# Kernel tuning notes

Hardware: AMD Instinct MI355X
Metric: run time of the kernel (lower is better)

Reference implementation:

```python
"""Hybrid streaming encoder step, YOCO-style dual path.

Layers 0..N_A-1: RMSNorm -> multi-scale retention (RetNet, chunkwise-recurrent, per-token causal) -> residual,
                 RMSNorm -> SwiGLU -> residual.
After layer N_A-1 the residual stream is RMSNorm-ed once and projected to ONE shared K/V (grouped, 4 kv heads)
and per-head log-forget values log f = log_sigmoid(w_f.x + b_f).
Layers N_A..DEPTH-1: RMSNorm -> query proj -> forgetting attention (FoX) over the shared K/V with logit bias
                 F[t]-F[s] (F = cumsum log f), per-token causal, 128-query blocks -> residual; RMSNorm -> SwiGLU -> residual.
Final RMSNorm.

Inputs:
  x_prompt   (BATCH, SEQ, D_MODEL)        first SEQ frames of BATCH new streams (positions 0..SEQ-1)
  x_sample   (DEC_BATCH, DEC_SEQ, D_MODEL) next frames of running streams (positions PAST_LEN..)
  state_ret  (N_A, DEC_BATCH, RET_HEADS, RET_DK, RET_DV)   retention state per A layer
  cache_k    (DEC_BATCH, PAST_LEN, FOX_KV_HEADS, FOX_HD)   shared keys
  cache_v    (DEC_BATCH, PAST_LEN, FOX_KV_HEADS, FOX_HD)   shared values
  cache_logf (DEC_BATCH, PAST_LEN, FOX_HEADS)              shared per-row log-forget values
  then weights.
Output tuple:
  (y_prompt (BATCH,SEQ,D), y_sample (DEC_BATCH,DEC_SEQ,D),
   ret_state_prompt (N_A,BATCH,H,DK,DV), k_prompt (BATCH,SEQ,KVH,HD), v_prompt (BATCH,SEQ,KVH,HD),
   logf_prompt (BATCH,SEQ,FOX_HEADS),
   ret_state_sample (N_A,DEC_BATCH,H,DK,DV), k_sample (DEC_BATCH,DEC_SEQ,KVH,HD), v_sample (DEC_BATCH,DEC_SEQ,KVH,HD),
   logf_sample (DEC_BATCH,DEC_SEQ,FOX_HEADS))
"""
import jax, jax.numpy as jnp
from jax import lax

D_MODEL = 2048
BATCH = 4
SEQ = 8192
DEPTH = 2
DEC_BATCH = 8
DEC_SEQ = 32
PAST_LEN = 1024

CHUNK = 64
N_A = DEPTH // 2
N_B = DEPTH - N_A
RET_HEADS = 8
RET_DK = D_MODEL // RET_HEADS
RET_DV = 2 * D_MODEL // RET_HEADS
RET_QK = RET_HEADS * RET_DK
RET_V = RET_HEADS * RET_DV
ROPE_BASE = 10000.0
FOX_HEADS = 16
FOX_HD = D_MODEL // FOX_HEADS
FOX_KV_HEADS = 4
FOX_GROUP = FOX_HEADS // FOX_KV_HEADS
Q_BLOCK = 128
D_FF = -(-8 * D_MODEL // (3 * 256)) * 256
NORM_EPS = 1e-6
GN_EPS = 1e-5


F32 = jnp.float32


def _rmsnorm(x, g):
    x32 = x.astype(F32)
    y = x32 * lax.rsqrt(jnp.mean(x32 * x32, axis=-1, keepdims=True) + NORM_EPS)
    return (y * g.astype(F32)).astype(x.dtype)


def _swiglu(xn, wg, wu, wd):
    return (jax.nn.silu(xn @ wg) * (xn @ wu)) @ wd


def _rope(x, pos):
    half = x.shape[-1] // 2
    inv = ROPE_BASE ** (-jnp.arange(half, dtype=F32) / half)
    ang = pos.astype(F32)[:, None] * inv[None, :]
    cos = jnp.cos(ang)[None, :, None, :]
    sin = jnp.sin(ang)[None, :, None, :]
    x1, x2 = x[..., :half], x[..., half:]
    return jnp.concatenate([x1 * cos - x2 * sin, x1 * sin + x2 * cos], axis=-1)


def _log_gamma():
    return jnp.log(1.0 - jnp.exp2(-5.0 - jnp.arange(RET_HEADS, dtype=F32)))


def _ret_chunk(S, q, k, v, lg):
    c = q.shape[1]
    idx = jnp.arange(c, dtype=F32)
    diff = idx[:, None] - idx[None, :]
    dmask = jnp.where(diff >= 0, jnp.exp(lg[:, None, None] * jnp.maximum(diff, 0.0)), 0.0)
    scores = jnp.einsum('blhd,bmhd->bhlm', q, k) * dmask[None]
    inner = jnp.einsum('bhlm,bmhe->blhe', scores, v)
    cross = jnp.einsum('blhd,bhde->blhe', q, S) * jnp.exp(lg[None, :] * (idx[:, None] + 1.0))[None, :, :, None]
    kw = jnp.exp(lg[None, :] * (c - 1.0 - idx)[:, None])
    S_new = jnp.exp(lg * c)[None, :, None, None] * S + jnp.einsum('blhd,blhe->bhde', k * kw[None, :, :, None], v)
    return S_new, inner + cross


def _retention(xn, S0, pos, w_in, w_o):
    B, L, _ = xn.shape
    proj = xn @ w_in
    q, k, v, g = jnp.split(proj, [RET_QK, 2 * RET_QK, 2 * RET_QK + RET_V], axis=-1)
    q = _rope(q.reshape(B, L, RET_HEADS, RET_DK).astype(F32), pos)
    k = _rope(k.reshape(B, L, RET_HEADS, RET_DK).astype(F32), pos) * (RET_DK ** -0.5)
    v = v.reshape(B, L, RET_HEADS, RET_DV).astype(F32)
    c = min(CHUNK, L)
    n = L // c
    def to_chunks(t):
        return t.reshape(B, n, c, *t.shape[2:]).swapaxes(0, 1)
    lg = _log_gamma()
    S_fin, o = lax.scan(lambda S, xs: _ret_chunk(S, xs[0], xs[1], xs[2], lg), S0.astype(F32),
                        (to_chunks(q), to_chunks(k), to_chunks(v)))
    o = o.swapaxes(0, 1).reshape(B, L, RET_HEADS, RET_DV)
    mu = jnp.mean(o, axis=-1, keepdims=True)
    var = jnp.mean(jnp.square(o - mu), axis=-1, keepdims=True)
    o = (o - mu) * lax.rsqrt(var + GN_EPS)
    o = o.reshape(B, L, RET_V) * jax.nn.silu(g.astype(F32))
    return o.astype(xn.dtype) @ w_o, S_fin


def _shared_kv(h, norm_kv, w_k, w_v, w_f, b_f):
    B, L, _ = h.shape
    hn = _rmsnorm(h, norm_kv)
    k = (hn @ w_k).reshape(B, L, FOX_KV_HEADS, FOX_HD)
    v = (hn @ w_v).reshape(B, L, FOX_KV_HEADS, FOX_HD)
    logf = jax.nn.log_sigmoid((hn @ w_f).astype(F32) + b_f.astype(F32))
    return k, v, logf


def _fox_block(q, fq, qpos, k, v, fk, kpos):
    s = jnp.einsum('bqkgd,bskd->bkgqs', q, k).astype(F32) * (FOX_HD ** -0.5)
    s = s + jnp.transpose(fq, (0, 2, 3, 1))[..., None] - jnp.transpose(fk, (0, 2, 3, 1))[..., None, :]
    mask = kpos[None, :] <= qpos[:, None]
    p = jax.nn.softmax(jnp.where(mask, s, -jnp.inf), axis=-1)
    return jnp.einsum('bkgqs,bskd->bqkgd', p.astype(v.dtype), v)


def _fox(xn, k, v, F, q_start, w_q, w_o):
    B, Lq, _ = xn.shape
    Lk = k.shape[1]
    q = (xn @ w_q).reshape(B, Lq, FOX_KV_HEADS, FOX_GROUP, FOX_HD)
    Fk = F.reshape(B, Lk, FOX_KV_HEADS, FOX_GROUP)
    Fq = Fk[:, q_start:]
    kpos = jnp.arange(Lk)
    qpos = q_start + jnp.arange(Lq)
    qblk = min(Q_BLOCK, Lq)
    nb = Lq // qblk
    def blocks(t):
        return t.reshape(B, nb, qblk, *t.shape[2:]).swapaxes(0, 1)
    o = lax.map(lambda a: _fox_block(a[0], a[1], a[2], k, v, Fk, kpos),
                (blocks(q), blocks(Fq), qpos.reshape(nb, qblk)))
    o = o.swapaxes(0, 1).reshape(B, Lq, FOX_HEADS * FOX_HD)
    return o @ w_o


def setup_inputs(seed: int = 0) -> dict:
    key = jax.random.key(seed)
    ks = jax.random.split(key, 24)
    def w(k, shape, fan_in):
        return jax.random.normal(k, shape, F32) * (fan_in ** -0.5)
    def gain(k, shape):
        return 1.0 + 0.02 * jax.random.normal(k, shape, F32)
    return {
        'x_prompt': jax.random.normal(ks[0], (BATCH, SEQ, D_MODEL), F32),
        'x_sample': jax.random.normal(ks[1], (DEC_BATCH, DEC_SEQ, D_MODEL), F32),
        'state_ret': 0.5 * jax.random.normal(ks[2], (N_A, DEC_BATCH, RET_HEADS, RET_DK, RET_DV), F32),
        'cache_k': jax.random.normal(ks[3], (DEC_BATCH, PAST_LEN, FOX_KV_HEADS, FOX_HD), F32),
        'cache_v': jax.random.normal(ks[4], (DEC_BATCH, PAST_LEN, FOX_KV_HEADS, FOX_HD), F32),
        'cache_logf': jax.nn.log_sigmoid(4.0 + jax.random.normal(ks[5], (DEC_BATCH, PAST_LEN, FOX_HEADS), F32)),
        'norm_mix': gain(ks[6], (DEPTH, D_MODEL)),
        'norm_ffn': gain(ks[7], (DEPTH, D_MODEL)),
        'norm_kv': gain(ks[8], (D_MODEL,)),
        'norm_final': gain(ks[9], (D_MODEL,)),
        'w_ret_in': w(ks[10], (N_A, D_MODEL, 2 * RET_QK + 2 * RET_V), D_MODEL),
        'w_ret_o': w(ks[11], (N_A, RET_V, D_MODEL), RET_V),
        'w_kv_k': w(ks[12], (D_MODEL, FOX_KV_HEADS * FOX_HD), D_MODEL),
        'w_kv_v': w(ks[13], (D_MODEL, FOX_KV_HEADS * FOX_HD), D_MODEL),
        'w_kv_f': w(ks[14], (D_MODEL, FOX_HEADS), D_MODEL),
        'b_kv_f': jnp.linspace(1.0, 6.0, FOX_HEADS, dtype=F32) + 0.1 * jax.random.normal(ks[15], (FOX_HEADS,), F32),
        'w_fox_q': w(ks[16], (N_B, D_MODEL, FOX_HEADS * FOX_HD), D_MODEL),
        'w_fox_o': w(ks[17], (N_B, FOX_HEADS * FOX_HD, D_MODEL), FOX_HEADS * FOX_HD),
        'w_ffn_gate': w(ks[18], (DEPTH, D_MODEL, D_FF), D_MODEL),
        'w_ffn_up': w(ks[19], (DEPTH, D_MODEL, D_FF), D_MODEL),
        'w_ffn_down': w(ks[20], (DEPTH, D_FF, D_MODEL), D_FF),
    }


def reference(x_prompt, x_sample, state_ret, cache_k, cache_v, cache_logf, norm_mix, norm_ffn, norm_kv,
              norm_final, w_ret_in, w_ret_o, w_kv_k, w_kv_v, w_kv_f, b_kv_f, w_fox_q, w_fox_o,
              w_ffn_gate, w_ffn_up, w_ffn_down):
    Bp, Lp, _ = x_prompt.shape
    Ls = x_sample.shape[1]
    past = cache_k.shape[1]
    pos_p = jnp.arange(Lp)
    pos_s = past + jnp.arange(Ls)
    hp, hs = x_prompt, x_sample
    S_p_list, S_s_list = [], []
    for layer in range(DEPTH):
        if layer < N_A:
            S0p = jnp.zeros((Bp, RET_HEADS, RET_DK, RET_DV), F32)
            yp, Sp = _retention(_rmsnorm(hp, norm_mix[layer]), S0p, pos_p, w_ret_in[layer], w_ret_o[layer])
            ys, Ss = _retention(_rmsnorm(hs, norm_mix[layer]), state_ret[layer], pos_s, w_ret_in[layer], w_ret_o[layer])
            S_p_list.append(Sp)
            S_s_list.append(Ss)
        else:
            if layer == N_A:
                k_p, v_p, lf_p = _shared_kv(hp, norm_kv, w_kv_k, w_kv_v, w_kv_f, b_kv_f)
                k_s, v_s, lf_s = _shared_kv(hs, norm_kv, w_kv_k, w_kv_v, w_kv_f, b_kv_f)
                F_p = jnp.cumsum(lf_p, axis=1)
                k_all = jnp.concatenate([cache_k.astype(k_s.dtype), k_s], axis=1)
                v_all = jnp.concatenate([cache_v.astype(v_s.dtype), v_s], axis=1)
                F_s = jnp.cumsum(jnp.concatenate([cache_logf.astype(F32), lf_s], axis=1), axis=1)
            j = layer - N_A
            yp = _fox(_rmsnorm(hp, norm_mix[layer]), k_p, v_p, F_p, 0, w_fox_q[j], w_fox_o[j])
            ys = _fox(_rmsnorm(hs, norm_mix[layer]), k_all, v_all, F_s, past, w_fox_q[j], w_fox_o[j])
        hp = hp + yp
        hs = hs + ys
        hp = hp + _swiglu(_rmsnorm(hp, norm_ffn[layer]), w_ffn_gate[layer], w_ffn_up[layer], w_ffn_down[layer])
        hs = hs + _swiglu(_rmsnorm(hs, norm_ffn[layer]), w_ffn_gate[layer], w_ffn_up[layer], w_ffn_down[layer])
    y_prompt = _rmsnorm(hp, norm_final)
    y_sample = _rmsnorm(hs, norm_final)
    ret_state_prompt = jnp.stack(S_p_list, axis=0)
    ret_state_sample = jnp.stack(S_s_list, axis=0)
    return (y_prompt, y_sample, ret_state_prompt, k_p, v_p, lf_p, ret_state_sample, k_s, v_s, lf_s)
```

## Files before the change

### kernel.hip

```cpp
#include <hip/hip_runtime.h>
#include <hip/hip_cooperative_groups.h>
#include <cstdio>
#include <cstdint>
namespace cg = cooperative_groups;
__device__ __forceinline__ int opaque_tid() { int t = threadIdx.x; asm volatile("" : "+v"(t)); return t; }
namespace pg8 {
#define PG8_LAS __attribute__((address_space(3)))
typedef unsigned short bf16_t;
typedef short bf16x8 __attribute__((ext_vector_type(8)));
typedef float f32x4 __attribute__((ext_vector_type(4)));
typedef unsigned u32x4 __attribute__((ext_vector_type(4)));
constexpr int BM = 256, BK = 64, HALF = 128, HTB = HALF * BK * 2  , STAGE_BYTES = 8 * HTB, NXCD = 8, WGM = 8;

__host__ __device__ __forceinline__ int lds_byte(int r, int c) { const int st = (r >> 4) * 2 + (c >> 5), rr = r & 15, cc = c & 31, ob = rr * 64 + cc * 2; return st * 1024 + (ob ^ (((ob >> 9) & 1) << 5)); }
__host__ __device__ __forceinline__ void stage_rc(int b, int& R, int& C) { const int st = b / 1024, sb = b % 1024, swz = sb ^ (((sb >> 9) & 1) << 5); R = (st >> 1) * 16 + swz / 64; C = (st & 1) * 32 + (swz % 64) / 2; }
__host__ __device__ __forceinline__ int perm32(int rho) { const int n = rho >> 4, i = rho & 15; return 8 * (i >> 2) + 4 * n + (i & 3); }

struct Unit { int pm, pn; };
struct Gemm { const bf16_t* A; const bf16_t* Bt; int M, N, K, lda; };

struct StaticOrder {
    int nM, nN, nwg, G, c;
    __host__ __device__ void init(int M, int N, int G_, int c_) { nM = M / BM; nN = N / BM; nwg = nM * nN; G = G_; c = c_; }
    __host__ __device__ bool next(int i, Unit& u) const {
// ... 577 lines not shown
constexpr int NWAVES = 8, LDS_BYTES = 149504;

struct Params { const float* in[21]; float* out; unsigned char* ws; };

__device__ __forceinline__ float wave_sum(float v) {
#pragma unroll
    for (int o = 1; o < 64; o <<= 1) v += __shfl_xor(v, o);
    return v;
}
__device__ __forceinline__ float bf2f(unsigned short b) { return __uint_as_float(((unsigned)b) << 16); }
__device__ __forceinline__ unsigned pk2(float lo, float hi) { return pg8::cvt_pk_bf16(lo, hi); }

__device__ __forceinline__ void transpose_item(const float* W, int K, int N, bf16_t* WT, int k0, int n0, int drow0, LAS float* scr, int lane, const float* gain = nullptr) {
#pragma unroll 8
    for (int i = 0; i < 32; ++i) { const int kk = 2 * i + (lane >> 5); scr[kk * 33 + (lane & 31)] = W[(size_t)(k0 + kk) * N + n0 + (lane & 31)] * (gain ? gain[k0 + kk] : 1.f); }
    asm volatile("s_waitcnt lgkmcnt(0)" ::: "memory");
    const int c = lane & 7;
#pragma unroll
    for (int j = 0; j < 4; ++j) { const int n = (lane >> 3) + 8 * j; const LAS float* s = scr + (8 * c) * 33 + n;
        u32x4 o; o.x = pk2(s[0 * 33], s[1 * 33]); o.y = pk2(s[2 * 33], s[3 * 33]); o.z = pk2(s[4 * 33], s[5 * 33]); o.w = pk2(s[6 * 33], s[7 * 33]);
        *(u32x4*)(WT + (size_t)(drow0 + n) * K + k0 + 8 * c) = o; }
    asm volatile("s_waitcnt lgkmcnt(0)" ::: "memory");
}
__device__ __forceinline__ void tr_plain(const float* W, int K, int N, bf16_t* WT, int row_off, LAS float* scr, int item, int lane, const float* gain = nullptr) {
    const int nblk = N / 32, kb = item / nblk, nb = item % nblk; transpose_item(W, K, N, WT, 64 * kb, 32 * nb, row_off + 32 * nb, scr, lane, gain);
}
__device__ __forceinline__ void tr_gu(const float* W, bf16_t* WT, int up, LAS float* scr, int item, int lane, const float* gain) {
    const int nblk = DFF / 32, kb = item / nblk, nb = item % nblk, n0 = 32 * nb; transpose_item(W, DM, DFF, WT, 64 * kb, n0, (n0 >> 7) * 256 + up * 128 + (n0 & 127), scr, lane, gain);
}
template <int MODE  >
__device__ __forceinline__ void rms_row(const float* xrow, const float* g1, bf16_t* o1, const float* g2, bf16_t* o2, float* of, int lane) {
    const f32x4* xr = (const f32x4*)xrow + lane;
    f32x4 v[8]; float s = 0.f;
#pragma unroll
    for (int j = 0; j < 8; ++j) { v[j] = xr[64 * j]; s += (v[j].x * v[j].x + v[j].y * v[j].y) + (v[j].z * v[j].z + v[j].w * v[j].w); }
    const float rs = 1.0f / sqrtf(wave_sum(s) * (1.f / DM) + 1e-6f);
#pragma unroll
    for (int j = 0; j < 8; ++j) { const f32x4 ga = ((const f32x4*)g1)[64 * j + lane]; const f32x4 y = v[j] * rs;
        if (MODE == 2) { ((f32x4*)of)[64 * j + lane] = y * ga; }
        else { u32x2 w; w.x = pk2(y.x * ga.x, y.y * ga.y); w.y = pk2(y.z * ga.z, y.w * ga.w); ((u32x2*)o1)[64 * j + lane] = w;
            if (MODE == 1) { const f32x4 gb = ((const f32x4*)g2)[64 * j + lane]; u32x2 w2; w2.x = pk2(y.x * gb.x, y.y * gb.y); w2.y = pk2(y.z * gb.z, y.w * gb.w); ((u32x2*)o2)[64 * j + lane] = w2; } } }
}

namespace ret {
constexpr int QOFF = 0, KOFF = 33792, STOFF = 67584, VOFF = 101376, POFF = 110592, RS = 528, VS = 144;
typedef short v4i16_t __attribute__((ext_vector_type(4)));
__device__ __forceinline__ bf16x8 frag_rm(const LAS char* base, int stride, int i0, int k0, int fr, int fq) { return *(const LAS bf16x8*)(base + (i0 + fr) * stride + (k0 + 8 * fq) * 2); }
__device__ __forceinline__ s16x4 tr4(const LAS char* p) { return __builtin_bit_cast(s16x4, __builtin_amdgcn_ds_read_tr16_b64_v4i16((LAS v4i16_t*)p)); }
__device__ __forceinline__ bf16x8 frag_tr(const LAS char* base, int stride, int k0, int i0, int fr, int fq) {
    const LAS char* p = base + (k0 + 8 * fq + (fr >> 2)) * stride + (i0 + 4 * (fr & 3)) * 2;
    const s16x4 a = tr4(p), b = tr4(p + 4 * stride);
    return (bf16x8){a[0], a[1], a[2], a[3], b[0], b[1], b[2], b[3]};
}
#define MFMA16(X, Y, C) __builtin_amdgcn_mfma_f32_16x16x32_bf16(X, Y, C, 0, 0, 0)
__device__ __forceinline__ void ret_item(LAS char* lds, const bf16_t* pin, bf16_t* pout  , int nchunks, int c, int h, int es, const float* S0, float* Sout) {
    const int tid = opaque_tid(), wid = __builtin_amdgcn_readfirstlane(tid >> 6), lane = tid & 63, fr = lane & 15, fq = lane >> 4, lt = wid >> 1, half = wid & 1;
    const float lg2 = __log2f(1.0f - exp2f(-5.0f - (float)h)), gam = exp2f(lg2), gc1 = exp2f(lg2 * (float)(c - 1));
    f32x4 accT[8];
    const int eT = 16 * lt + fr;
#pragma unroll
    for (int i = 0; i < 8; ++i) { const int d0 = 16 * (8 * half + i) + 4 * fq;
#pragma unroll
        for (int r = 0; r < 4; ++r) accT[i][r] = S0 ? S0[(size_t)(d0 + r) * 512 + es * 64 + eT] : 0.f;
        u32x2 w; w.x = pk2(accT[i][0], accT[i][1]); w.y = pk2(accT[i][2], accT[i][3]); *(LAS u32x2*)(lds + STOFF + eT * RS + d0 * 2) = w; }
    u32x4 rq[4], rk[4], rv;
    const bf16_t* gq = pin + h * 256; const bf16_t* gk = pin + 2048 + h * 256; const bf16_t* gv = pin + 4096 + h * 512 + es * 64;
#define RET_LOAD(n) do { _Pragma("unroll") for (int i = 0; i < 4; ++i) { const int p = tid + 512 * i, row = p >> 5, ch = p & 31; const size_t go = (size_t)((n) * 64 + row) * NPROJ + ch * 8; \
            if (row < c) { rq[i] = *(const u32x4*)(gq + go); rk[i] = *(const u32x4*)(gk + go); } else { rq[i] = (u32x4){0u, 0u, 0u, 0u}; rk[i] = (u32x4){0u, 0u, 0u, 0u}; } } \
        { const int row = tid >> 3, ch = tid & 7; if (row < c) rv = *(const u32x4*)(gv + (size_t)((n) * 64 + row) * NPROJ + ch * 8); else rv = (u32x4){0u, 0u, 0u, 0u}; } } while (0)
    RET_LOAD(0);
    for (int n = 0; n < nchunks; ++n) {
#pragma unroll
        for (int i = 0; i < 4; ++i) { const int p = tid + 512 * i, row = p >> 5, ch = p & 31; *(LAS u32x4*)(lds + QOFF + row * RS + ch * 16) = rq[i]; *(LAS u32x4*)(lds + KOFF + row * RS + ch * 16) = rk[i]; }
        *(LAS u32x4*)(lds + VOFF + (tid >> 3) * VS + (tid & 7) * 16) = rv;
        if (n + 1 < nchunks) RET_LOAD(n + 1);
        __syncthreads();
        f32x4 accS[2], accC[2];
#pragma unroll
        for (int j = 0; j < 2; ++j) { accS[j] = (f32x4){0.f, 0.f, 0.f, 0.f}; accC[j] = (f32x4){0.f, 0.f, 0.f, 0.f}; }
#pragma unroll
        for (int ks = 0; ks < 8; ++ks) { const int k0 = 32 * ks;
            const bf16x8 yq = frag_rm(lds + QOFF, RS, 16 * lt, k0, fr, fq);
#pragma unroll
            for (int j = 0; j < 2; ++j) { const bf16x8 xk = frag_rm(lds + KOFF, RS, 16 * (2 * half + j), k0, fr, fq); accS[j] = MFMA16(xk, yq, accS[j]); }
#pragma unroll
            for (int j = 0; j < 2; ++j) { const bf16x8 xs = frag_rm(lds + STOFF, RS, 16 * (2 * half + j), k0, fr, fq); accC[j] = MFMA16(xs, yq, accC[j]); } }
        const int lrow = 16 * lt + fr;
#pragma unroll
        for (int j = 0; j < 2; ++j) { const int m0 = 16 * (2 * half + j) + 4 * fq; f32x4 s = accS[j];
#pragma unroll
            for (int r = 0; r < 4; ++r) s[r] = (m0 + r <= lrow) ? s[r] : 0.f;
            u32x2 w; w.x = pk2(s[0], s[1]); w.y = pk2(s[2], s[3]); *(LAS u32x2*)(lds + POFF + lrow * VS + m0 * 2) = w; }
        __syncthreads();
        f32x4 accO[2];
#pragma unroll
        for (int j = 0; j < 2; ++j) accO[j] = accC[j] * gam;
#pragma unroll
        for (int ks = 0; ks < 2; ++ks) { const int k0 = 32 * ks;
            const bf16x8 yp = frag_rm(lds + POFF, VS, 16 * lt, k0, fr, fq);
#pragma unroll
            for (int j = 0; j < 2; ++j) { const bf16x8 xv = frag_tr(lds + VOFF, VS, k0, 16 * (2 * half + j), fr, fq); accO[j] = MFMA16(xv, yp, accO[j]); } }
        if (lrow < c) {
#pragma unroll
            for (int j = 0; j < 2; ++j) { u32x2 w; w.x = pk2(accO[j][0], accO[j][1]); w.y = pk2(accO[j][2], accO[j][3]);
                *(u32x2*)(pout + (size_t)(n * 64 + lrow) * 4096 + h * 512 + es * 64 + 16 * (2 * half + j) + 4 * fq) = w; } }
#pragma unroll
        for (int i = 0; i < 8; ++i) accT[i] = accT[i] * gam;
#pragma unroll
        for (int ks = 0; ks < 2; ++ks) { const int k0 = 32 * ks;
            const bf16x8 yv = frag_tr(lds + VOFF, VS, k0, 16 * lt, fr, fq);
#pragma unroll
            for (int i = 0; i < 8; ++i) { const bf16x8 xk = frag_tr(lds + KOFF, RS, k0, 16 * (8 * half + i), fr, fq); accT[i] = MFMA16(xk, yv, accT[i]); } }
#pragma unroll
        for (int i = 0; i < 8; ++i) { accT[i] = accT[i] * gc1; const int d0 = 16 * (8 * half + i) + 4 * fq;
            u32x2 w; w.x = pk2(accT[i][0], accT[i][1]); w.y = pk2(accT[i][2], accT[i][3]); *(LAS u32x2*)(lds + STOFF + eT * RS + d0 * 2) = w; }
        __syncthreads();
    }
#undef RET_LOAD
#pragma unroll
    for (int i = 0; i < 8; ++i) { const int d0 = 16 * (8 * half + i) + 4 * fq;
#pragma unroll
        for (int r = 0; r < 4; ++r) Sout[(size_t)(d0 + r) * 512 + es * 64 + eT] = accT[i][r]; }
}
}
__device__ __forceinline__ void sample_attn(LAS char* lds, const bf16_t* QBp, const bf16_t* KALL, const bf16_t* VALL, const float* FS, bf16_t* AO) {
    const int tid = opaque_tid(), wid = __builtin_amdgcn_readfirstlane(tid >> 6), lane = tid & 63;
    LAS float* qf = (LAS float*)(lds + wid * 5120); LAS float* pf = qf + 128;
    const int gw = blockIdx.x * NWAVES + wid, NGW = gridDim.x * NWAVES;
    for (int item = gw; item < 8 * 16 * 32; item += NGW) {
        const int b = item >> 9, h = (item >> 5) & 15, qi = item & 31, kvh = h >> 2, qpos = PASTL + qi, row = TP + b * 32 + qi;
        const bf16_t* q = QBp + (size_t)row * DM + h * 128;
        qf[lane] = bf2f(q[lane]); qf[lane + 64] = bf2f(q[lane + 64]);
        asm volatile("s_waitcnt lgkmcnt(0)" ::: "memory");
        const float* F = FS + (size_t)(b * 16 + h) * LKS; const float Fq = F[qpos];
        const bf16_t* Kb = KALL + (size_t)b * LKS * 512 + kvh * 128; const bf16_t* Vb = VALL + (size_t)b * LKS * 512 + kvh * 128;
        float sc[17]; float mx = -1e30f;
#pragma unroll
        for (int t = 0; t < 17; ++t) { const int j = lane + 64 * t; float s = -__builtin_inff();
            if (j <= qpos) { const u32x4* kr = (const u32x4*)(Kb + (size_t)j * 512); float a = 0.f;
#pragma unroll 4
                for (int c8 = 0; c8 < 16; ++c8) { const u32x4 kv = kr[c8]; const LAS f32x4* qq = (const LAS f32x4*)(qf + 8 * c8); const f32x4 q0 = qq[0], q1 = qq[1];
                    a += __uint_as_float(kv.x << 16) * q0.x + __uint_as_float(kv.x & 0xffff0000u) * q0.y + __uint_as_float(kv.y << 16) * q0.z + __uint_as_float(kv.y & 0xffff0000u) * q0.w
                       + __uint_as_float(kv.z << 16) * q1.x + __uint_as_float(kv.z & 0xffff0000u) * q1.y + __uint_as_float(kv.w << 16) * q1.z + __uint_as_float(kv.w & 0xffff0000u) * q1.w; }
                s = a * 0.08838834764831845f + (Fq - F[j]); }
            sc[t] = s; mx = fmaxf(mx, s); }
#pragma unroll
        for (int o = 1; o < 64; o <<= 1) mx = fmaxf(mx, __shfl_xor(mx, o));
        float sum = 0.f;
#pragma unroll
        for (int t = 0; t < 17; ++t) { const float p = __expf(sc[t] - mx); sum += p; pf[lane + 64 * t] = p; }
        sum = wave_sum(sum);
        asm volatile("s_waitcnt lgkmcnt(0)" ::: "memory");
        float o0 = 0.f, o1 = 0.f;
        for (int j = 0; j <= qpos; ++j) { const float p = pf[j]; const unsigned vv = *(const unsigned*)(Vb + (size_t)j * 512 + 2 * lane);
            o0 += p * __uint_as_float(vv << 16); o1 += p * __uint_as_float(vv & 0xffff0000u); }
        const float inv = 1.0f / sum;
        *(unsigned*)(AO + (size_t)row * DM + h * 128 + 2 * lane) = pk2(o0 * inv, o1 * inv);
        asm volatile("s_waitcnt lgkmcnt(0)" ::: "memory");
    }
}

#define KARG(i) ((unsigned char*)(((const volatile __attribute__((address_space(4))) unsigned long long*)__builtin_amdgcn_kernarg_segment_ptr())[i]))
#define INF(i) ((const float*)KARG(i))
#define OUTP ((float*)KARG(21))
#define WSP (KARG(22))
#define BIGP (KARG(22) + WS_BIG)
#define PH_IDS const int tid = opaque_tid(), lane = tid & 63, wave = __builtin_amdgcn_readfirstlane(tid >> 6); const int G = gridDim.x, gw = blockIdx.x * NWAVES + wave, NGW = G * NWAVES; const size_t gt = (size_t)blockIdx.x * 512 + tid, NGT = (size_t)G * 512; (void)lane; (void)gw; (void)NGW; (void)gt; (void)NGT

__device__ __forceinline__ void ph_prologue(LAS unsigned char* lds) {
    PH_IDS; unsigned char* ws = WSP;
    bf16_t* WIN = (bf16_t*)(ws + WS_WIN); bf16_t* WRO = (bf16_t*)(ws + WS_WRO); bf16_t* WGU0 = (bf16_t*)(ws + WS_WGU0); bf16_t* WGU1 = (bf16_t*)(ws + WS_WGU1);
    bf16_t* WDN0 = (bf16_t*)(ws + WS_WDN0); bf16_t* WDN1 = (bf16_t*)(ws + WS_WDN1); bf16_t* WO = (bf16_t*)(ws + WS_WO); bf16_t* WKVF = (bf16_t*)(ws + WS_WKVF);
    LAS float* scr = (LAS float*)(lds + wave * 16384);
    constexpr int I0 = 32 * 384, I1 = 64 * 64, IG = 32 * 176, ID = 88 * 64, IQ = 32 * 64, IK = 32 * 16;
    constexpr int NIT = I0 + I1 + 4 * IG + 2 * ID + 2 * IQ + 2 * IK;
    for (int it = gw; it < NIT; it += NGW) { int r = it;
        if (r < I0) { tr_plain(INF(10), DM, NPROJ, WIN, 0, scr, r, lane); continue; } r -= I0;
        if (r < I1) { tr_plain(INF(11), 4096, DM, WRO, 0, scr, r, lane); continue; } r -= I1;
        if (r < IG) { tr_gu(INF(18), WGU0, 0, scr, r, lane, INF(7)); continue; } r -= IG;
        if (r < IG) { tr_gu(INF(19), WGU0, 1, scr, r, lane, INF(7)); continue; } r -= IG;
        if (r < IG) { tr_gu(INF(18) + (size_t)DM * DFF, WGU1, 0, scr, r, lane, INF(7) + DM); continue; } r -= IG;
        if (r < IG) { tr_gu(INF(19) + (size_t)DM * DFF, WGU1, 1, scr, r, lane, INF(7) + DM); continue; } r -= IG;
        if (r < ID) { tr_plain(INF(20), DFF, DM, WDN0, 0, scr, r, lane); continue; } r -= ID;
        if (r < ID) { tr_plain(INF(20) + (size_t)DFF * DM, DFF, DM, WDN1, 0, scr, r, lane); continue; } r -= ID;
        if (r < IQ) { tr_plain(INF(16), DM, DM, WKVF, 1280, scr, r, lane, INF(6) + DM); continue; } r -= IQ;
        if (r < IQ) { tr_plain(INF(17), DM, DM, WO, 0, scr, r, lane); continue; } r -= IQ;
        if (r < IK) { tr_plain(INF(12), DM, 512, WKVF, 0, scr, r, lane, INF(8)); continue; } r -= IK;
        tr_plain(INF(13), DM, 512, WKVF, 512, scr, r, lane, INF(8));
    }
    { const float* wf = INF(14); const float* nkv = INF(8);
      for (size_t i = gt; i < (size_t)256 * DM; i += NGT) { const int r = (int)(i >> 11), k = (int)(i & 2047); WKVF[(size_t)(1024 + r) * DM + k] = r < 16 ? (bf16_t)(pk2(wf[k * 16 + r] * nkv[k], 0.f) & 0xffffu) : (bf16_t)0; }
      float* ssq = (float*)(ws + WS_SSQ); for (size_t i = gt; i < (size_t)3 * TALL; i += NGT) ssq[i] = 0.f; }
    { float* COS = (float*)(ws + WS_COS); float* SIN = (float*)(ws + WS_SIN);
      for (size_t i = gt; i < (size_t)SEQ * 128; i += NGT) { const int pos = (int)(i >> 7), d = (int)(i & 127);
        const float inv = exp2f(-(float)d * (13.287712379549449f / 128.f));
        const double rev = (double)pos * (double)inv * 0.15915494309189535; const float fr = (float)(rev - __builtin_floor(rev));
        COS[i] = __builtin_amdgcn_cosf(fr); SIN[i] = __builtin_amdgcn_sinf(fr); } }
    { const float* x_p = INF(0); const float* x_s = INF(1); const float* nm = INF(6); bf16_t* XN0 = (bf16_t*)OUTP;
      for (int m = gw; m < TALL; m += NGW) rms_row<0>(m < TP ? x_p + (size_t)m * DM : x_s + (size_t)(m - TP) * DM, nm, XN0 + (size_t)m * DM, nullptr, nullptr, nullptr, lane); }
}
__device__ __forceinline__ void ph_retin(LAS unsigned char* lds) {
    unsigned char* ws = WSP;
    pg8::Gemm g{(const bf16_t*)OUTP, (const bf16_t*)(ws + WS_WIN), TALL, NPROJ, DM, DM}; pg8::StaticOrder S; S.init(TALL, NPROJ, (int)gridDim.x, (int)blockIdx.x);
    pg8::EpiRetIn E{(bf16_t*)(ws + WS_BIG), (const float*)(ws + WS_COS), (const float*)(ws + WS_SIN)};
    pg8::gemm_phase<pg8::EpiRetIn, pg8::StaticOrder, true, true>(lds, g, S, E);
}
__device__ __forceinline__ void ph_retention(LAS unsigned char* lds) {
    const int G = gridDim.x;
    for (int it = blockIdx.x; it < 256; it += G) { const int bh = (it & 7) * 4 + (it >> 6), es = (it >> 3) & 7, b = bh >> 3, h = bh & 7;
        ret::ret_item((LAS char*)lds, (const bf16_t*)BIGP + (size_t)b * SEQ * NPROJ, (bf16_t*)OUTP + (size_t)b * SEQ * 4096, 128, 64, h, es, nullptr, OUTP + OUT_SP + (size_t)(b * 8 + h) * 256 * 512); }
    for (int it = blockIdx.x; it < 512; it += G) { const int bh = (it & 7) * 8 + (it >> 6), es = (it >> 3) & 7, b = bh >> 3, h = bh & 7;
        ret::ret_item((LAS char*)lds, (const bf16_t*)BIGP + (size_t)(TP + b * 32) * NPROJ, (bf16_t*)OUTP + (size_t)(TP + b * 32) * 4096, 1, 32, h, es, INF(2) + (size_t)(b * 8 + h) * 256 * 512, OUTP + OUT_SS + (size_t)(b * 8 + h) * 256 * 512); }
}
__device__ __forceinline__ void ph_groupnorm() {
    PH_IDS; bf16_t* PROJ = (bf16_t*)BIGP; const bf16_t* OB = (const bf16_t*)OUTP;
    for (int it = gw; it < TALL * 8; it += NGW) { const int row = it >> 3, h = it & 7;
        bf16_t* op = PROJ + (size_t)row * NPROJ + 4096 + h * 512 + lane * 8; const u32x4 ov = *(const u32x4*)(OB + (size_t)row * 4096 + h * 512 + lane * 8), gv = *(const u32x4*)(op + 4096);
        float o[8], g[8]; const unsigned ow[4] = {ov.x, ov.y, ov.z, ov.w}, gwd[4] = {gv.x, gv.y, gv.z, gv.w};
#pragma unroll
        for (int j = 0; j < 4; ++j) { o[2 * j] = __uint_as_float(ow[j] << 16); o[2 * j + 1] = __uint_as_float(ow[j] & 0xffff0000u); g[2 * j] = __uint_as_float(gwd[j] << 16); g[2 * j + 1] = __uint_as_float(gwd[j] & 0xffff0000u); }
        float s = 0.f;
#pragma unroll
        for (int j = 0; j < 8; ++j) s += o[j];
        const float mu = wave_sum(s) * (1.f / 512.f); float q = 0.f;
#pragma unroll
        for (int j = 0; j < 8; ++j) { o[j] -= mu; q += o[j] * o[j]; }
        const float rstd = 1.0f / sqrtf(wave_sum(q) * (1.f / 512.f) + 1e-5f);
#pragma unroll
        for (int j = 0; j < 8; ++j) o[j] = o[j] * rstd * pg8::silu_f(g[j]);
        u32x4 w; w.x = pk2(o[0], o[1]); w.y = pk2(o[2], o[3]); w.z = pk2(o[4], o[5]); w.w = pk2(o[6], o[7]); *(u32x4*)op = w; }
}
template <bool FIRST> __device__ __forceinline__ void ph_res_gemm(LAS unsigned char* lds, unsigned char* a_ptr, size_t w_off, int K, int lda, bf16_t* hb, int ssq_idx) {
    unsigned char* ws = WSP; float* Hres = OUTP + OUT_Y;
    pg8::Gemm g{(const bf16_t*)a_ptr, (const bf16_t*)(ws + w_off), TALL, DM, K, lda}; pg8::StaticOrder S; S.init(TALL, DM, (int)gridDim.x, (int)blockIdx.x);
    pg8::EpiRes E{FIRST ? INF(0) : Hres, FIRST ? INF(1) : Hres + (size_t)TP * DM, Hres, hb, ssq_idx >= 0 ? (float*)(ws + WS_SSQ) + (size_t)ssq_idx * TALL : nullptr};
    pg8::gemm_phase<pg8::EpiRes, pg8::StaticOrder, true, true>(lds, g, S, E);
}
template <int MODE> __device__ __forceinline__ void ph_rms(const float* g1, size_t o1_off, const float* g2, size_t o2_off) {
    PH_IDS; float* Hres = OUTP + OUT_Y; unsigned char* ws = WSP;
    for (int m = gw; m < TALL; m += NGW) rms_row<MODE>(Hres + (size_t)m * DM, g1, (bf16_t*)(ws + o1_off) + (size_t)m * DM, g2, (bf16_t*)(ws + o2_off) + (size_t)m * DM, Hres + (size_t)m * DM, lane);
}
__device__ __forceinline__ void ph_cache_cvt() {
    PH_IDS; const float* cache_k = INF(3); const float* cache_v = INF(4); bf16_t* KALL = (bf16_t*)(BIGP + BIG_KALL); bf16_t* VALL = (bf16_t*)(BIGP + BIG_VALL);
    for (size_t i = gt; i < (size_t)8 * PASTL * 512 / 4; i += NGT) { const size_t e = i * 4, b = e / ((size_t)PASTL * 512), r = e % ((size_t)PASTL * 512);
        const f32x4 kv = *(const f32x4*)(cache_k + e), vv = *(const f32x4*)(cache_v + e); u32x2 w; w.x = pk2(kv.x, kv.y); w.y = pk2(kv.z, kv.w); *(u32x2*)(KALL + b * LKS * 512 + r) = w;
        w.x = pk2(vv.x, vv.y); w.y = pk2(vv.z, vv.w); *(u32x2*)(VALL + b * LKS * 512 + r) = w; }
}
__device__ __forceinline__ void ph_kvfq(LAS unsigned char* lds) {
    unsigned char* ws = WSP; unsigned char* big = ws + WS_BIG; float* out = OUTP;
    pg8::Gemm g{(const bf16_t*)(big + BIG_XN), (const bf16_t*)(ws + WS_WKVF), TALL, 3328, DM, DM}; pg8::StaticOrder S; S.init(TALL, 3328, (int)gridDim.x, (int)blockIdx.x);
    pg8::EpiKVFQ E{out + OUT_KP, out + OUT_VP, out + OUT_LFP, out + OUT_KS, out + OUT_VS, out + OUT_LFS, (bf16_t*)(big + BIG_KB), (bf16_t*)(big + BIG_VB), (bf16_t*)(big + BIG_KALL), (bf16_t*)(big + BIG_VALL),
                    (bf16_t*)(big + BIG_ACT), INF(15), (const float*)(ws + WS_SSQ) + (size_t)1 * TALL};
    pg8::gemm_phase<pg8::EpiKVFQ, pg8::StaticOrder, true, true>(lds, g, S, E);
}
__device__ __forceinline__ void ph_cumsum(LAS unsigned char* lds) {
    PH_IDS; const float* cache_lf = INF(5); const float* out = OUTP; float* FB = (float*)(WSP + WS_FB); float* FS = (float*)(WSP + WS_FS);
    for (int it = blockIdx.x; it < 64 + 128; it += G) {
        LAS float* wtot = (LAS float*)lds;
        const bool smp = it >= 64; const int bh = smp ? it - 64 : it, b = bh >> 4, h = bh & 15, Ls = smp ? LKS : SEQ, per = smp ? 3 : 16, j0 = tid * per;
        float v[16]; float s = 0.f;
#pragma unroll
        for (int i = 0; i < 16; ++i) { const int j = j0 + i; float x = 0.f;
            if (i < per && j < Ls) x = smp ? (j < PASTL ? cache_lf[((size_t)b * PASTL + j) * 16 + h] : out[OUT_LFS + ((size_t)b * 32 + (j - PASTL)) * 16 + h]) : out[OUT_LFP + ((size_t)b * SEQ + j) * 16 + h];
            s += x; v[i] = s; }
        float inc = s;
#pragma unroll
        for (int o = 1; o < 64; o <<= 1) { const float t = __shfl_up(inc, o); if (lane >= o) inc += t; }
        if (lane == 63) wtot[wave] = inc;
        __syncthreads();
        float base = inc - s;
        for (int w = 0; w < wave; ++w) base += wtot[w];
#pragma unroll
        for (int i = 0; i < 16; ++i) { const int j = j0 + i; if (i < per && j < Ls) { const float F = base + v[i];
            if (smp) FS[(size_t)bh * LKS + j] = F; else FB[(size_t)bh * SEQ + j] = -F * 11.313708498984761f; } }
        __syncthreads();
    }
}
__device__ __forceinline__ void ph_attn(unsigned char* lds_raw) {
    unsigned char* ws = WSP; unsigned char* big = ws + WS_BIG;
    fox::attn_phase((char*)lds_raw, (const bf16_t*)(big + BIG_ACT), (const bf16_t*)(big + BIG_KB), (const bf16_t*)(big + BIG_VB), (bf16_t*)(big + BIG_XN), (const float*)(ws + WS_FB));
}
__device__ __forceinline__ void ph_sattn(LAS unsigned char* lds) {
    unsigned char* ws = WSP; unsigned char* big = ws + WS_BIG;
    sample_attn((LAS char*)lds, (const bf16_t*)(big + BIG_ACT), (const bf16_t*)(big + BIG_KALL), (const bf16_t*)(big + BIG_VALL), (const float*)(ws + WS_FS), (bf16_t*)(big + BIG_XN));
}
__device__ __forceinline__ void ph_gateup(LAS unsigned char* lds, const unsigned char* a_ptr, size_t w_off, int ssq_idx) {
    unsigned char* ws = WSP; unsigned char* big = ws + WS_BIG;
    pg8::Gemm g{(const bf16_t*)a_ptr, (const bf16_t*)(ws + w_off), TALL, 2 * DFF, DM, DM}; pg8::StaticOrder S; S.init(TALL, 2 * DFF, (int)gridDim.x, (int)blockIdx.x);
    pg8::EpiSwiglu E{(bf16_t*)(big + BIG_ACT), (const float*)(ws + WS_SSQ) + (size_t)ssq_idx * TALL};
    pg8::gemm_phase<pg8::EpiSwiglu, pg8::StaticOrder, true, true>(lds, g, S, E);
}

__global__ void __launch_bounds__(NWAVES * 64, 2) yoco_fwd(Params P) {
    extern __shared__ __attribute__((aligned(16))) unsigned char lds_raw[];
    cg::grid_group grid = cg::this_grid();
    LAS unsigned char* lds = (LAS unsigned char*)lds_raw;
    ph_prologue(lds);                                                                                   grid.sync();
    ph_retin(lds);                                                                                      grid.sync();
    ph_retention(lds);                                                                                  grid.sync();
    ph_groupnorm();                                                                                     grid.sync();
    ph_res_gemm<true>(lds, BIGP + 4096 * 2, WS_WRO, 4096, NPROJ, (bf16_t*)(OUTP + OUT_KP), 0);            grid.sync();
    ph_gateup(lds, (const unsigned char*)(OUTP + OUT_KP), WS_WGU0, 0);                                  grid.sync();
    ph_res_gemm<false>(lds, BIGP + BIG_ACT, WS_WDN0, DFF, DFF, (bf16_t*)(BIGP + BIG_XN), 1); ph_cache_cvt();   grid.sync();
    ph_kvfq(lds);                                                                                       grid.sync();
    ph_cumsum(lds);                                                                                     grid.sync();
    ph_attn(lds_raw); __syncthreads(); ph_sattn(lds);                                                   grid.sync();
    ph_res_gemm<false>(lds, BIGP + BIG_XN, WS_WO, DM, DM, (bf16_t*)(BIGP + BIG_HKV), 2);                grid.sync();
    ph_gateup(lds, BIGP + BIG_HKV, WS_WGU1, 2);                                                         grid.sync();
    ph_res_gemm<false>(lds, BIGP + BIG_ACT, WS_WDN1, DFF, DFF, nullptr, -1);                            grid.sync();
    ph_rms<2>(INF(9), 0, nullptr, 0);
}

extern "C" void kernel_launch(void* const* d_in, const int* in_sizes, int n_in, void* d_out, int out_size, void* d_ws, size_t ws_size, hipStream_t stream) {
    static int grid = 0;
    if (grid == 0) {
        if (n_in != 21 || ws_size < WS_END) { fprintf(stderr, "kernel_launch: unexpected n_in %d / ws_size %zu (need %zu)\n", n_in, ws_size, (size_t)WS_END); grid = -1; return; }
        int dev = 0, cus = 0, per_cu = 0;
        (void)hipGetDevice(&dev); (void)hipDeviceGetAttribute(&cus, hipDeviceAttributeMultiprocessorCount, dev);
        if (hipFuncSetAttribute((const void*)yoco_fwd, hipFuncAttributeMaxDynamicSharedMemorySize, LDS_BYTES) != hipSuccess) { fprintf(stderr, "kernel_launch: hipFuncSetAttribute failed\n"); grid = -1; return; }
        if (hipOccupancyMaxActiveBlocksPerMultiprocessor(&per_cu, (const void*)yoco_fwd, NWAVES * 64, LDS_BYTES) != hipSuccess || per_cu < 1) { fprintf(stderr, "kernel_launch: occupancy query says %d\n", per_cu); per_cu = 1; }
        (void)hipGetLastError();
        grid = cus > 0 ? cus : 256;
    }
    if (grid < 0) return;
    Params p{};
    for (int i = 0; i < 21; ++i) p.in[i] = (const float*)d_in[i];
    p.out = (float*)d_out; p.ws = (unsigned char*)d_ws;
    void* args[] = {&p};
    hipError_t e = hipLaunchCooperativeKernel((const void*)yoco_fwd, dim3(grid), dim3(NWAVES * 64), args, LDS_BYTES, stream);
    if (e != hipSuccess) fprintf(stderr, "cooperative launch failed: %s (grid %d)\n", hipGetErrorString(e), grid);
}
```

Before: 10.47 ms.

## Defer weight conversions into later phases, split sample-row residual GEMMs, unroll PV loop

Most weight transposes and conversions move out of the prologue into two later phases, where they run alongside the residual GEMMs on blocks other than the first eight, so they overlap with GEMM tail work instead of stalling the start. The sample rows of the last two residual GEMMs are split off into a dedicated small MFMA GEMV-style routine, so the main tiled GEMM covers only prompt rows and avoids a padded tile row. The sample attention PV loop is unrolled by 8 with batched loads and now runs over a fixed length, relying on zeroed probabilities past qpos. This adds phase-level load imbalance risk and more code paths.

```diff
diff --git a/kernel.hip b/kernel.hip
--- a/kernel.hip
+++ b/kernel.hip
@@ -753,8 +753,12 @@
         sum = wave_sum(sum);
         asm volatile("s_waitcnt lgkmcnt(0)" ::: "memory");
         float o0 = 0.f, o1 = 0.f;
-        for (int j = 0; j <= qpos; ++j) { const float p = pf[j]; const unsigned vv = *(const unsigned*)(Vb + (size_t)j * 512 + 2 * lane);
-            o0 += p * __uint_as_float(vv << 16); o1 += p * __uint_as_float(vv & 0xffff0000u); }
+        for (int j = 0; j < PASTL + 32; j += 8) {
+            unsigned vv[8]; float p[8];
+#pragma unroll
+            for (int u = 0; u < 8; ++u) { vv[u] = *(const unsigned*)(Vb + (size_t)(j + u) * 512 + 2 * lane); p[u] = pf[j + u]; }
+#pragma unroll
+            for (int u = 0; u < 8; ++u) { o0 += p[u] * __uint_as_float(vv[u] << 16); o1 += p[u] * __uint_as_float(vv[u] & 0xffff0000u); } }
         const float inv = 1.0f / sum;
         *(unsigned*)(AO + (size_t)row * DM + h * 128 + 2 * lane) = pk2(o0 * inv, o1 * inv);
         asm volatile("s_waitcnt lgkmcnt(0)" ::: "memory");
@@ -770,24 +774,12 @@
 
 __device__ __forceinline__ void ph_prologue(LAS unsigned char* lds) {
     PH_IDS; unsigned char* ws = WSP;
-    bf16_t* WIN = (bf16_t*)(ws + WS_WIN); bf16_t* WRO = (bf16_t*)(ws + WS_WRO); bf16_t* WGU0 = (bf16_t*)(ws + WS_WGU0); bf16_t* WGU1 = (bf16_t*)(ws + WS_WGU1);
-    bf16_t* WDN0 = (bf16_t*)(ws + WS_WDN0); bf16_t* WDN1 = (bf16_t*)(ws + WS_WDN1); bf16_t* WO = (bf16_t*)(ws + WS_WO); bf16_t* WKVF = (bf16_t*)(ws + WS_WKVF);
+    bf16_t* WIN = (bf16_t*)(ws + WS_WIN); bf16_t* WRO = (bf16_t*)(ws + WS_WRO); bf16_t* WKVF = (bf16_t*)(ws + WS_WKVF);
     LAS float* scr = (LAS float*)(lds + wave * 16384);
-    constexpr int I0 = 32 * 384, I1 = 64 * 64, IG = 32 * 176, ID = 88 * 64, IQ = 32 * 64, IK = 32 * 16;
-    constexpr int NIT = I0 + I1 + 4 * IG + 2 * ID + 2 * IQ + 2 * IK;
-    for (int it = gw; it < NIT; it += NGW) { int r = it;
+    constexpr int I0 = 32 * 384, I1 = 64 * 64;
+    for (int it = gw; it < I0 + I1; it += NGW) { int r = it;
         if (r < I0) { tr_plain(INF(10), DM, NPROJ, WIN, 0, scr, r, lane); continue; } r -= I0;
-        if (r < I1) { tr_plain(INF(11), 4096, DM, WRO, 0, scr, r, lane); continue; } r -= I1;
-        if (r < IG) { tr_gu(INF(18), WGU0, 0, scr, r, lane, INF(7)); continue; } r -= IG;
-        if (r < IG) { tr_gu(INF(19), WGU0, 1, scr, r, lane, INF(7)); continue; } r -= IG;
-        if (r < IG) { tr_gu(INF(18) + (size_t)DM * DFF, WGU1, 0, scr, r, lane, INF(7) + DM); continue; } r -= IG;
-        if (r < IG) { tr_gu(INF(19) + (size_t)DM * DFF, WGU1, 1, scr, r, lane, INF(7) + DM); continue; } r -= IG;
-        if (r < ID) { tr_plain(INF(20), DFF, DM, WDN0, 0, scr, r, lane); continue; } r -= ID;
-        if (r < ID) { tr_plain(INF(20) + (size_t)DFF * DM, DFF, DM, WDN1, 0, scr, r, lane); continue; } r -= ID;
-        if (r < IQ) { tr_plain(INF(16), DM, DM, WKVF, 1280, scr, r, lane, INF(6) + DM); continue; } r -= IQ;
-        if (r < IQ) { tr_plain(INF(17), DM, DM, WO, 0, scr, r, lane); continue; } r -= IQ;
-        if (r < IK) { tr_plain(INF(12), DM, 512, WKVF, 0, scr, r, lane, INF(8)); continue; } r -= IK;
-        tr_plain(INF(13), DM, 512, WKVF, 512, scr, r, lane, INF(8));
+        tr_plain(INF(11), 4096, DM, WRO, 0, scr, r, lane);
     }
     { const float* wf = INF(14); const float* nkv = INF(8);
       for (size_t i = gt; i < (size_t)256 * DM; i += NGT) { const int r = (int)(i >> 11), k = (int)(i & 2047); WKVF[(size_t)(1024 + r) * DM + k] = r < 16 ? (bf16_t)(pk2(wf[k * 16 + r] * nkv[k], 0.f) & 0xffffu) : (bf16_t)0; }
@@ -800,6 +792,31 @@
     { const float* x_p = INF(0); const float* x_s = INF(1); const float* nm = INF(6); bf16_t* XN0 = (bf16_t*)OUTP;
       for (int m = gw; m < TALL; m += NGW) rms_row<0>(m < TP ? x_p + (size_t)m * DM : x_s + (size_t)(m - TP) * DM, nm, XN0 + (size_t)m * DM, nullptr, nullptr, nullptr, lane); }
 }
+template <int JOB> __device__ __forceinline__ void ph_conv(LAS unsigned char* lds) {
+    const int tid = opaque_tid(), lane = tid & 63, wave = __builtin_amdgcn_readfirstlane(tid >> 6);
+    const int G = gridDim.x, first = G > 16 ? 8 : 0;
+    if ((int)blockIdx.x < first) return;
+    const int gw = ((int)blockIdx.x - first) * NWAVES + wave, NGW = (G - first) * NWAVES;
+    unsigned char* ws = WSP; LAS float* scr = (LAS float*)(lds + wave * 16384);
+    constexpr int IG = 32 * 176, ID = 88 * 64, IQ = 32 * 64, IK = 32 * 16;
+    if (JOB == 1) {
+        bf16_t* WGU0 = (bf16_t*)(ws + WS_WGU0); bf16_t* WDN0 = (bf16_t*)(ws + WS_WDN0);
+        for (int it = gw; it < 2 * IG + ID; it += NGW) { int r = it;
+            if (r < IG) { tr_gu(INF(18), WGU0, 0, scr, r, lane, INF(7)); continue; } r -= IG;
+            if (r < IG) { tr_gu(INF(19), WGU0, 1, scr, r, lane, INF(7)); continue; } r -= IG;
+            tr_plain(INF(20), DFF, DM, WDN0, 0, scr, r, lane); }
+    } else {
+        bf16_t* WGU1 = (bf16_t*)(ws + WS_WGU1); bf16_t* WDN1 = (bf16_t*)(ws + WS_WDN1); bf16_t* WO = (bf16_t*)(ws + WS_WO); bf16_t* WKVF = (bf16_t*)(ws + WS_WKVF);
+        for (int it = gw; it < 2 * IQ + 2 * IK + 2 * IG + ID; it += NGW) { int r = it;
+            if (r < IQ) { tr_plain(INF(16), DM, DM, WKVF, 1280, scr, r, lane, INF(6) + DM); continue; } r -= IQ;
+            if (r < IK) { tr_plain(INF(12), DM, 512, WKVF, 0, scr, r, lane, INF(8)); continue; } r -= IK;
+            if (r < IK) { tr_plain(INF(13), DM, 512, WKVF, 512, scr, r, lane, INF(8)); continue; } r -= IK;
+            if (r < IQ) { tr_plain(INF(17), DM, DM, WO, 0, scr, r, lane); continue; } r -= IQ;
+            if (r < IG) { tr_gu(INF(18) + (size_t)DM * DFF, WGU1, 0, scr, r, lane, INF(7) + DM); continue; } r -= IG;
+            if (r < IG) { tr_gu(INF(19) + (size_t)DM * DFF, WGU1, 1, scr, r, lane, INF(7) + DM); continue; } r -= IG;
+            tr_plain(INF(20) + (size_t)DFF * DM, DFF, DM, WDN1, 0, scr, r, lane); }
+    }
+}
 __device__ __forceinline__ void ph_retin(LAS unsigned char* lds) {
     unsigned char* ws = WSP;
     pg8::Gemm g{(const bf16_t*)OUTP, (const bf16_t*)(ws + WS_WIN), TALL, NPROJ, DM, DM}; pg8::StaticOrder S; S.init(TALL, NPROJ, (int)gridDim.x, (int)blockIdx.x);
@@ -831,11 +848,39 @@
         for (int j = 0; j < 8; ++j) o[j] = o[j] * rstd * pg8::silu_f(g[j]);
         u32x4 w; w.x = pk2(o[0], o[1]); w.y = pk2(o[2], o[3]); w.z = pk2(o[4], o[5]); w.w = pk2(o[6], o[7]); *(u32x4*)op = w; }
 }
-template <bool FIRST> __device__ __forceinline__ void ph_res_gemm(LAS unsigned char* lds, unsigned char* a_ptr, size_t w_off, int K, int lda, bf16_t* hb, int ssq_idx) {
+template <bool FIRST, int MROWS = TALL> __device__ __forceinline__ void ph_res_gemm(LAS unsigned char* lds, unsigned char* a_ptr, size_t w_off, int K, int lda, bf16_t* hb, int ssq_idx) {
     unsigned char* ws = WSP; float* Hres = OUTP + OUT_Y;
-    pg8::Gemm g{(const bf16_t*)a_ptr, (const bf16_t*)(ws + w_off), TALL, DM, K, lda}; pg8::StaticOrder S; S.init(TALL, DM, (int)gridDim.x, (int)blockIdx.x);
+    pg8::Gemm g{(const bf16_t*)a_ptr, (const bf16_t*)(ws + w_off), MROWS, DM, K, lda}; pg8::StaticOrder S; S.init(MROWS, DM, (int)gridDim.x, (int)blockIdx.x);
     pg8::EpiRes E{FIRST ? INF(0) : Hres, FIRST ? INF(1) : Hres + (size_t)TP * DM, Hres, hb, ssq_idx >= 0 ? (float*)(ws + WS_SSQ) + (size_t)ssq_idx * TALL : nullptr};
     pg8::gemm_phase<pg8::EpiRes, pg8::StaticOrder, true, true>(lds, g, S, E);
+}
+__device__ __forceinline__ void ph_sample_res(const unsigned char* a_ptr, int lda, size_t w_off, int K, bf16_t* hb, int ssq_idx) {
+    const int tid = opaque_tid(), lane = tid & 63, wave = __builtin_amdgcn_readfirstlane(tid >> 6), fr = lane & 15, fq = lane >> 4;
+    unsigned char* ws = WSP; float* Hs = OUTP + OUT_Y + (size_t)TP * DM;
+    const bf16_t* A = (const bf16_t*)a_ptr; const bf16_t* Wt = (const bf16_t*)(ws + w_off);
+    float* ssq = ssq_idx >= 0 ? (float*)(ws + WS_SSQ) + (size_t)ssq_idx * TALL + TP : nullptr;
+    for (int it = blockIdx.x; it < 256; it += gridDim.x) {
+        const int n0 = (it >> 1) * 16, row = (it & 1) * 128 + 16 * wave + fr;
+        const bf16_t* bp = Wt + (size_t)(n0 + fr) * K + 8 * fq; const bf16_t* ap = A + (size_t)row * lda + 8 * fq;
+        f32x4 acc = {0.f, 0.f, 0.f, 0.f};
+        bf16x8 bA[8], aA[8], bB[8], aB[8];
+#define SR_LOAD(B_, A_, kk) do { _Pragma("unroll") for (int s_ = 0; s_ < 8; ++s_) { B_[s_] = *(const bf16x8*)(bp + (kk) + 32 * s_); A_[s_] = *(const bf16x8*)(ap + (kk) + 32 * s_); } } while (0)
+#define SR_MMA(B_, A_) do { _Pragma("unroll") for (int s_ = 0; s_ < 8; ++s_) acc = __builtin_amdgcn_mfma_f32_16x16x32_bf16(B_[s_], A_[s_], acc, 0, 0, 0); } while (0)
+        SR_LOAD(bA, aA, 0);
+        for (int k0 = 0; k0 < K; k0 += 512) {
+            SR_LOAD(bB, aB, k0 + 256);
+            SR_MMA(bA, aA);
+            if (k0 + 512 < K) SR_LOAD(bA, aA, k0 + 512);
+            SR_MMA(bB, aB);
+        }
+#undef SR_LOAD
+#undef SR_MMA
+        float* o = Hs + (size_t)row * DM + n0 + 4 * fq;
+        const f32x4 v = *(const f32x4*)o + acc; *(f32x4*)o = v;
+        if (hb) { u32x2 w; w.x = pk2(v[0], v[1]); w.y = pk2(v[2], v[3]); *(u32x2*)(hb + (size_t)(TP + row) * DM + n0 + 4 * fq) = w; }
+        if (ssq) { float ss = (v[0] * v[0] + v[1] * v[1]) + (v[2] * v[2] + v[3] * v[3]); ss += __shfl_xor(ss, 16); ss += __shfl_xor(ss, 32);
+            if (fq == 0) (void)__hip_atomic_fetch_add(ssq + row, ss, __ATOMIC_RELAXED, __HIP_MEMORY_SCOPE_AGENT); }
+    }
 }
 template <int MODE> __device__ __forceinline__ void ph_rms(const float* g1, size_t o1_off, const float* g2, size_t o2_off) {
     PH_IDS; float* Hres = OUTP + OUT_Y; unsigned char* ws = WSP;
@@ -900,15 +945,15 @@
     ph_retin(lds);                                                                                      grid.sync();
     ph_retention(lds);                                                                                  grid.sync();
     ph_groupnorm();                                                                                     grid.sync();
-    ph_res_gemm<true>(lds, BIGP + 4096 * 2, WS_WRO, 4096, NPROJ, (bf16_t*)(OUTP + OUT_KP), 0);            grid.sync();
+    ph_res_gemm<true>(lds, BIGP + 4096 * 2, WS_WRO, 4096, NPROJ, (bf16_t*)(OUTP + OUT_KP), 0); ph_conv<1>(lds);   grid.sync();
     ph_gateup(lds, (const unsigned char*)(OUTP + OUT_KP), WS_WGU0, 0);                                  grid.sync();
-    ph_res_gemm<false>(lds, BIGP + BIG_ACT, WS_WDN0, DFF, DFF, (bf16_t*)(BIGP + BIG_XN), 1); ph_cache_cvt();   grid.sync();
+    ph_res_gemm<false>(lds, BIGP + BIG_ACT, WS_WDN0, DFF, DFF, (bf16_t*)(BIGP + BIG_XN), 1); ph_cache_cvt(); ph_conv<2>(lds);   grid.sync();
     ph_kvfq(lds);                                                                                       grid.sync();
     ph_cumsum(lds);                                                                                     grid.sync();
     ph_attn(lds_raw); __syncthreads(); ph_sattn(lds);                                                   grid.sync();
-    ph_res_gemm<false>(lds, BIGP + BIG_XN, WS_WO, DM, DM, (bf16_t*)(BIGP + BIG_HKV), 2);                grid.sync();
+    ph_res_gemm<false, TP>(lds, BIGP + BIG_XN, WS_WO, DM, DM, (bf16_t*)(BIGP + BIG_HKV), 2); ph_sample_res(BIGP + BIG_XN + (size_t)TP * DM * 2, DM, WS_WO, DM, (bf16_t*)(BIGP + BIG_HKV), 2);   grid.sync();
     ph_gateup(lds, BIGP + BIG_HKV, WS_WGU1, 2);                                                         grid.sync();
-    ph_res_gemm<false>(lds, BIGP + BIG_ACT, WS_WDN1, DFF, DFF, nullptr, -1);                            grid.sync();
+    ph_res_gemm<false, TP>(lds, BIGP + BIG_ACT, WS_WDN1, DFF, DFF, nullptr, -1); ph_sample_res(BIGP + BIG_ACT + (size_t)TP * DFF * 2, DFF, WS_WDN1, DFF, nullptr, -1);   grid.sync();
     ph_rms<2>(INF(9), 0, nullptr, 0);
 }
 
```

After: 10.27 ms. Within noise of the previous version (-1.9%).
